# Kernel tuning notes

Hardware: AMD Instinct MI355X
Metric: run time of the kernel (lower is better)

## Reference

```python
import math
import jax, jax.numpy as jnp
from jax import lax

D_MODEL = 2048
BATCH = 8
SEQ = 2048
DEPTH = 1

GRID_W = 64
CTX_LEN = 256
HEAD_DIM = 128
N_HEADS = 8
N_KV_HEADS = 2
GROUP = N_HEADS // N_KV_HEADS
WINDOW = 128
BLOCK = 128
NBAND = -(-WINDOW // BLOCK)
BAND = (2 * NBAND + 1) * BLOCK
ROT_HALF = HEAD_DIM // 2
ROPE_BASE = 10000.0
SSM_WIDTH = D_MODEL // 4
SSM_GROUP = 16
SSM_GROUPS = SSM_WIDTH // SSM_GROUP
SSM_STATE = 64
D_FF = 4 * D_MODEL
Q_W = N_HEADS * HEAD_DIM
KV_W = N_KV_HEADS * HEAD_DIM
IN_COLS = Q_W + 2 * KV_W + SSM_WIDTH + 2 * D_MODEL
SPLIT_AT = (Q_W, Q_W + KV_W, Q_W + 2 * KV_W, Q_W + 2 * KV_W + SSM_WIDTH,
            Q_W + 2 * KV_W + SSM_WIDTH + D_MODEL)
ALPHA = (2.0 * DEPTH) ** 0.25
BETA = (8.0 * DEPTH) ** -0.25
LN_EPS = 1e-6
NEG_INF = -1e30


def layer_norm(x):
    xf = x.astype(jnp.float32)
    mu = jnp.mean(xf, -1, keepdims=True)
    var = jnp.mean(jnp.square(xf - mu), -1, keepdims=True)
    return ((xf - mu) * lax.rsqrt(var + LN_EPS)).astype(x.dtype)


def post_norm(x, g, b):
    return layer_norm(x) * g + b


def axial_rope_tables(n_tokens):
    rows = n_tokens // GRID_W
    row = jnp.repeat(jnp.arange(rows), GRID_W)
    col = jnp.tile(jnp.arange(GRID_W), rows)
    n_freq = ROT_HALF // 2
    freqs = ROPE_BASE ** (-jnp.arange(n_freq, dtype=jnp.float32) / n_freq)
    ang_r = row.astype(jnp.float32)[:, None] * freqs
    ang_c = col.astype(jnp.float32)[:, None] * freqs
    ang = jnp.concatenate([ang_r, ang_r, ang_c, ang_c], -1)
    return jnp.cos(ang), jnp.sin(ang)


def rotate_axial(x):
    h = ROT_HALF // 2
    a, b = x[..., :ROT_HALF], x[..., ROT_HALF:]
    return jnp.concatenate([-a[..., h:], a[..., :h], -b[..., h:], b[..., :h]], -1)


def apply_rope(x, cos, sin):
    cos = cos[:, None, :].astype(x.dtype)
    sin = sin[:, None, :].astype(x.dtype)
    return x * cos + rotate_axial(x) * sin


def windowed_gqa_latent(q, k, v, k_ctx, v_ctx, sink):
    bsz, n_tok = q.shape[0], q.shape[1]
    n_ctx = k_ctx.shape[1]
    nb = n_tok // BLOCK
    scale = HEAD_DIM ** -0.5
    qb = q.reshape(bsz, nb, BLOCK, N_KV_HEADS, GROUP, HEAD_DIM)

    def band(t):
        tp = jnp.pad(t, ((0, 0), (NBAND * BLOCK, NBAND * BLOCK), (0, 0), (0, 0)))
        tp = tp.reshape(bsz, nb + 2 * NBAND, BLOCK, N_KV_HEADS, HEAD_DIM)
        return jnp.concatenate([tp[:, j:j + nb] for j in range(2 * NBAND + 1)], axis=2)

    kb, vb = band(k), band(v)
    q_pos = jnp.arange(n_tok).reshape(nb, BLOCK)
    k_pos = (jnp.arange(nb)[:, None] - NBAND) * BLOCK + jnp.arange(BAND)[None, :]
    valid = ((jnp.abs(q_pos[:, :, None] - k_pos[:, None, :]) <= WINDOW)
             & (k_pos >= 0)[:, None, :] & (k_pos < n_tok)[:, None, :])
    s_loc = jnp.einsum('bnqkgd,bnjkd->bnkgqj', qb, kb, preferred_element_type=jnp.float32) * scale
    s_loc = jnp.where(valid[None, :, None, None], s_loc, NEG_INF)
    s_ctx = jnp.einsum('bnqkgd,bckd->bnkgqc', qb, k_ctx, preferred_element_type=jnp.float32) * scale
    s_sink = jnp.broadcast_to(sink.astype(jnp.float32).reshape(1, 1, N_KV_HEADS, GROUP, 1, 1),
                              s_loc.shape[:-1] + (1,))
    p = jax.nn.softmax(jnp.concatenate([s_loc, s_ctx, s_sink], -1), axis=-1).astype(v.dtype)
    out = (jnp.einsum('bnkgqj,bnjkd->bnqkgd', p[..., :BAND], vb)
           + jnp.einsum('bnkgqc,bckd->bnqkgd', p[..., BAND:BAND + n_ctx], v_ctx))
    return out.reshape(bsz, n_tok, Q_W)


def context_attention(q, k, v, sink):
    bsz, n_ctx = q.shape[0], q.shape[1]
    scale = HEAD_DIM ** -0.5
    qg = q.reshape(bsz, n_ctx, N_KV_HEADS, GROUP, HEAD_DIM)
    s = jnp.einsum('bqkgd,bckd->bkgqc', qg, k, preferred_element_type=jnp.float32) * scale
    s_sink = jnp.broadcast_to(sink.astype(jnp.float32).reshape(1, N_KV_HEADS, GROUP, 1, 1),
                              s.shape[:-1] + (1,))
    p = jax.nn.softmax(jnp.concatenate([s, s_sink], -1), axis=-1).astype(v.dtype)
    out = jnp.einsum('bkgqc,bckd->bqkgd', p[..., :n_ctx], v)
    return out.reshape(bsz, n_ctx, Q_W)


def s5_discretise(a_re, a_im, log_dt, b_re, b_im):
    lam = lax.complex(a_re.astype(jnp.float32), a_im.astype(jnp.float32))
    dt = jnp.exp(log_dt.astype(jnp.float32))[:, None]
    lam_bar = jnp.exp(lam * dt)
    b = lax.complex(b_re.astype(jnp.float32), b_im.astype(jnp.float32))
    b_bar = ((lam_bar - 1.0) / lam)[..., None] * b
    return lam_bar, b_bar


def _linear_recurrence(e1, e2):
    a1, b1 = e1
    a2, b2 = e2
    return a1 * a2, a2 * b1 + b2


def s5_scan(u, lam_bar, b_bar, reverse, s0=None):
    bu = jnp.einsum('blgh,gph->blgp', u, b_bar)
    if s0 is not None:
        edge = u.shape[1] - 1 if reverse else 0
        bu = bu.at[:, edge].add(lam_bar * s0)
    a = jnp.broadcast_to(lam_bar, bu.shape)
    _, s = lax.associative_scan(_linear_recurrence, (a, bu), reverse=reverse, axis=1)
    return s


def s5_readout(s, c_re, c_im):
    cmat = lax.complex(c_re.astype(jnp.float32), c_im.astype(jnp.float32))
    return jnp.real(jnp.einsum('blgp,ghp->blgh', s, cmat))


def s5_bidirectional(u_lat, u_ctx, a_re, a_im, log_dt, b_re, b_im, c_re, c_im, d_skip, need_ctx):
    ul = u_lat.astype(jnp.float32).reshape(u_lat.shape[0], u_lat.shape[1], SSM_GROUPS, SSM_GROUP)
    uc = u_ctx.astype(jnp.float32).reshape(u_ctx.shape[0], u_ctx.shape[1], SSM_GROUPS, SSM_GROUP)
    dsk = d_skip.astype(jnp.float32)
    y_lat = dsk * ul
    y_ctx = dsk * uc
    for direction, reverse in enumerate((False, True)):
        lam_bar, b_bar = s5_discretise(a_re[direction], a_im[direction], log_dt[direction],
                                       b_re[direction], b_im[direction])
        s_ctx = s5_scan(uc, lam_bar, b_bar, reverse)
        s_init = s_ctx[:, 0] if reverse else s_ctx[:, -1]
        s_lat = s5_scan(ul, lam_bar, b_bar, reverse, s_init)
        y_lat = y_lat + s5_readout(s_lat, c_re[direction], c_im[direction])
        if need_ctx:
            y_ctx = y_ctx + s5_readout(s_ctx, c_re[direction], c_im[direction])
    y_lat = y_lat.reshape(u_lat.shape).astype(u_lat.dtype)
    y_ctx = y_ctx.reshape(u_ctx.shape).astype(u_ctx.dtype) if need_ctx else None
    return y_lat, y_ctx


def gelu_glu(y, w_glu):
    z = jax.nn.gelu(y) @ w_glu
    return z[..., :SSM_WIDTH] * jax.nn.sigmoid(z[..., SSM_WIDTH:])


def hybrid_mixer(h_lat, h_ctx, w_in, attn_sink, a_re, a_im, log_dt, b_re, b_im, c_re, c_im, d_skip,
                 w_glu, w_attn_up, w_ssm_up, w_out, need_ctx):
    q_l, k_l, v_l, u_l, ga_l, gs_l = jnp.split(h_lat @ w_in, SPLIT_AT, axis=-1)
    q_c, k_c, v_c, u_c, ga_c, gs_c = jnp.split(h_ctx @ w_in, SPLIT_AT, axis=-1)

    def heads(t, n):
        return t.reshape(t.shape[0], t.shape[1], n, HEAD_DIM)

    cos, sin = axial_rope_tables(h_lat.shape[1])
    q_l = apply_rope(heads(q_l, N_HEADS), cos, sin)
    k_l = apply_rope(heads(k_l, N_KV_HEADS), cos, sin)
    k_c, v_c = heads(k_c, N_KV_HEADS), heads(v_c, N_KV_HEADS)
    attn_l = windowed_gqa_latent(q_l, k_l, heads(v_l, N_KV_HEADS), k_c, v_c, attn_sink)
    ssm_l, ssm_c = s5_bidirectional(u_l, u_c, a_re, a_im, log_dt, b_re, b_im, c_re, c_im, d_skip, need_ctx)

    def merge(attn, ssm, ga, gs):
        attn_d = attn @ w_attn_up
        ssm_d = gelu_glu(ssm, w_glu) @ w_ssm_up
        return (jax.nn.sigmoid(ga) * attn_d + jax.nn.sigmoid(gs) * ssm_d) @ w_out

    y_lat = merge(attn_l, ssm_l, ga_l, gs_l)
    y_ctx = None
    if need_ctx:
        attn_c = context_attention(heads(q_c, N_HEADS), k_c, v_c, attn_sink)
        y_ctx = merge(attn_c, ssm_c, ga_c, gs_c)
    return y_lat, y_ctx


def squared_relu_mlp(h, w1, b1, w2, b2):
    return jnp.square(jax.nn.relu(h @ w1 + b1)) @ w2 + b2


def setup_inputs(seed: int = 0) -> dict:
    key = jax.random.key(seed)
    ks = jax.random.split(key, 28)
    f32 = jnp.float32

    def nrm(k, shape, s):
        return jax.random.normal(k, shape, f32) * s

    G, P, HG = SSM_GROUPS, SSM_STATE, SSM_GROUP
    return {
        'x': nrm(ks[0], (BATCH, SEQ, D_MODEL), 1.0),
        'c': nrm(ks[1], (BATCH, D_MODEL), 1.0),
        'ctx': nrm(ks[2], (BATCH, CTX_LEN, D_MODEL), 1.0),
        'c_ctx': nrm(ks[3], (D_MODEL,), 1.0),
        'w_ada': nrm(ks[4], (DEPTH, D_MODEL, 6 * D_MODEL), D_MODEL ** -0.5),
        'b_ada': nrm(ks[5], (DEPTH, 6 * D_MODEL), 0.01),
        'w_in': nrm(ks[6], (DEPTH, D_MODEL, IN_COLS), D_MODEL ** -0.5),
        'attn_sink': nrm(ks[7], (DEPTH, N_HEADS), 0.5),
        'ssm_a_re': -0.5 + nrm(ks[8], (DEPTH, 2, G, P), 0.01),
        'ssm_a_im': jnp.pi * jnp.arange(P, dtype=f32) + nrm(ks[9], (DEPTH, 2, G, P), 0.01),
        'ssm_log_dt': jax.random.uniform(ks[10], (DEPTH, 2, G), f32, math.log(1e-3), math.log(1e-1)),
        'ssm_b_re': nrm(ks[11], (DEPTH, 2, G, P, HG), (2 * HG) ** -0.5),
        'ssm_b_im': nrm(ks[12], (DEPTH, 2, G, P, HG), (2 * HG) ** -0.5),
        'ssm_c_re': nrm(ks[13], (DEPTH, 2, G, HG, P), P ** -0.5),
        'ssm_c_im': nrm(ks[14], (DEPTH, 2, G, HG, P), P ** -0.5),
        'ssm_d': nrm(ks[15], (DEPTH, G, HG), 0.5),
        'w_glu': nrm(ks[16], (DEPTH, SSM_WIDTH, 2 * SSM_WIDTH), SSM_WIDTH ** -0.5),
        'w_attn_up': nrm(ks[17], (DEPTH, Q_W, D_MODEL), Q_W ** -0.5),
        'w_ssm_up': nrm(ks[18], (DEPTH, SSM_WIDTH, D_MODEL), SSM_WIDTH ** -0.5),
        'w_out': nrm(ks[19], (DEPTH, D_MODEL, D_MODEL), BETA * D_MODEL ** -0.5),
        'ln_mix_g': 1.0 + nrm(ks[20], (DEPTH, D_MODEL), 0.01),
        'ln_mix_b': nrm(ks[21], (DEPTH, D_MODEL), 0.01),
        'w_mlp1': nrm(ks[22], (DEPTH, D_MODEL, D_FF), D_MODEL ** -0.5),
        'b_mlp1': nrm(ks[23], (DEPTH, D_FF), 0.01),
        'w_mlp2': nrm(ks[24], (DEPTH, D_FF, D_MODEL), BETA * D_FF ** -0.5),
        'b_mlp2': nrm(ks[25], (DEPTH, D_MODEL), 0.01),
        'ln_mlp_g': 1.0 + nrm(ks[26], (DEPTH, D_MODEL), 0.01),
        'ln_mlp_b': nrm(ks[27], (DEPTH, D_MODEL), 0.01),
    }


def reference(x, c, ctx, c_ctx, w_ada, b_ada, w_in, attn_sink, ssm_a_re, ssm_a_im, ssm_log_dt,
              ssm_b_re, ssm_b_im, ssm_c_re, ssm_c_im, ssm_d, w_glu, w_attn_up, w_ssm_up, w_out,
              ln_mix_g, ln_mix_b, w_mlp1, b_mlp1, w_mlp2, b_mlp2, ln_mlp_g, ln_mlp_b):
    ctx_s = ctx
    for layer in range(DEPTH):
        last = layer == DEPTH - 1
# ... rest of the reference not shown
```

## Files before the change

kernel.hip:

```cpp
#include <hip/hip_runtime.h>
#include <hip/hip_cooperative_groups.h>
#include <cstdio>
#include <cstdint>
namespace cg = cooperative_groups;

#ifndef N_LAUNCH_MODE
#define N_LAUNCH_MODE 1
#endif

#ifndef PROBE_MASK
#define PROBE_MASK 0
#endif
#define LAS __attribute__((address_space(3)))
typedef unsigned short bf16_t;
typedef short bf16x8 __attribute__((ext_vector_type(8)));
typedef float f32x4 __attribute__((ext_vector_type(4)));
typedef float f32x2 __attribute__((ext_vector_type(2)));
typedef unsigned u32x4 __attribute__((ext_vector_type(4)));
typedef unsigned u32x2 __attribute__((ext_vector_type(2)));

constexpr int DM = 2048, NB = 8, SEQ = 2048, CTXL = 256, HD = 128, NH = 8;
constexpr int QW = 1024, SW = 512, INC = 6144, DFF = 8192;
constexpr int MLAT = NB * SEQ, MCTX = NB * CTXL, MALL = MLAT + MCTX;
constexpr int KROWS = SEQ + CTXL;
constexpr int S5ROWS = 1280;
constexpr float ALPHA_F = 1.189207115002721f;
constexpr float LN_EPS = 1e-6f;
constexpr float LOG2E = 1.4426950408889634f;
constexpr float QSCALE = 0.08838834764831845f * LOG2E;
constexpr int NSTEPS = 15;

constexpr size_t MiB = 1u << 20;
constexpr size_t WS_WTIN = 1 * MiB, WS_WTGLU = 25 * MiB, WS_WTAUP = 26 * MiB, WS_WTSUP = 30 * MiB, WS_WTOUT = 32 * MiB, WS_WTM1 = 40 * MiB, WS_WTM2 = 72 * MiB;
constexpr size_t WS_WMAT = 104 * MiB, WS_MMAT = 108 * MiB, WS_MOD = 116 * MiB, WS_ROPE = 117 * MiB, WS_LAMT = 117 * MiB + 512 * 1024;
constexpr size_t WS_HALL = 128 * MiB;
constexpr size_t WS_ATTN = 128 * MiB;
constexpr size_t WS_SLOC = 160 * MiB;
constexpr size_t WS_QB = 200 * MiB, WS_KB = 232 * MiB, WS_VT = 241 * MiB;
constexpr size_t WS_SACT = 250 * MiB;
constexpr size_t WS_MERG = 200 * MiB;
constexpr size_t WS_U = 266 * MiB;
constexpr size_t WS_SGA = 306 * MiB, WS_SGS = 370 * MiB;
constexpr size_t WS_SGLU = 434 * MiB;
constexpr size_t WS_HID = 128 * MiB;
constexpr size_t WS_H2 = 384 * MiB;
constexpr size_t WS_NEED = 450 * MiB;

constexpr int LDS_BYTES = 147456;

struct Params { const float* in[28]; float* out; unsigned char* ws; int lo, hi; };
#define KP ((const __attribute__((address_space(4))) Params*)__builtin_amdgcn_kernarg_segment_ptr())
__device__ __forceinline__ int lane_id() { int l; asm volatile("v_mbcnt_lo_u32_b32 %0, -1, 0\n\tv_mbcnt_hi_u32_b32 %0, -1, %0" : "=v"(l)); return l; }

__device__ __forceinline__ unsigned f2bf(float f) { unsigned u = __builtin_bit_cast(unsigned, f); return (u + 0x7fffu + ((u >> 16) & 1u)) >> 16; }
__device__ __forceinline__ unsigned pk2(float lo, float hi) { return f2bf(lo) | (f2bf(hi) << 16); }
__device__ __forceinline__ unsigned cvt_pk_bf16(float lo, float hi) { unsigned r; asm volatile("v_cvt_pk_bf16_f32 %0, %1, %2" : "=v"(r) : "v"(lo), "v"(hi)); return r; }
__device__ __forceinline__ float bflo(unsigned w) { return __builtin_bit_cast(float, w << 16); }
__device__ __forceinline__ float bfhi(unsigned w) { return __builtin_bit_cast(float, w & 0xffff0000u); }
__device__ __forceinline__ float sigmoidf_(float x) { return 1.f / (1.f + __expf(-x)); }
__device__ __forceinline__ float gelu_tanh(float x) { const float u = 1.5957691216057308f * (x + 0.044715f * x * x * x); return x * sigmoidf_(u); }
__device__ __forceinline__ float wave_sum(float v) {
#pragma unroll
    for (int o = 1; o < 64; o <<= 1) v += __shfl_xor(v, o);
    return v;
}
#define LDS_WAIT() asm volatile("s_waitcnt lgkmcnt(0)" ::: "memory")

constexpr int BM = 256, BK = 64, HALF = 128, HTB = HALF * BK * 2;
__device__ __forceinline__ int lds_byte(int r, int c) { const int st = (r >> 4) * 2 + (c >> 5), rr = r & 15, cc = c & 31, ob = rr * 64 + cc * 2; return st * 1024 + (ob ^ (((ob >> 9) & 1) << 5)); }
__device__ __forceinline__ void stage_rc(int b, int& R, int& C) { const int st = b / 1024, sb = b % 1024, swz = sb ^ (((sb >> 9) & 1) << 5); R = (st >> 1) * 16 + swz / 64; C = (st & 1) * 32 + (swz % 64) / 2; }
__device__ __forceinline__ int perm32(int rho) { const int n = rho >> 4, i = rho & 15; return 8 * (i >> 2) + 4 * n + (i & 3); }

struct Unit { int pm, pn; };
struct Gemm { const bf16_t* A; const bf16_t* Bt; int lda, ldb, K; };
struct Order {
    int mode, nM, nN, nwg, G, c;
    __device__ __forceinline__ bool next(int i, Unit& u) const {
        const int L = i * G + c; if (L >= nwg) return false;
        if (mode == 2) { const int g = L / nM, ii = L - g * nM; u.pm = g * 5 + ii; u.pn = g; return true; }
        if (mode == 1 && L >= 1536) { const int t = L - 1536; u.pm = 64 + (t >> 2); u.pn = 4 + (t & 3); return true; }
        const int nw = nM * nN; int wgid = L; { const int q = nw / 8, r = nw % 8, xcd = wgid % 8, off = wgid / 8; wgid = (xcd < r ? xcd * (q + 1) : r * (q + 1) + (xcd - r) * q) + off; }
        const int nig = 8 * nN, gid = wgid / nig, fm = gid * 8, gsz = (nM - fm) < 8 ? (nM - fm) : 8;
        u.pm = fm + ((wgid % nig) % gsz); u.pn = (wgid % nig) / gsz; return true;
    }
};

enum EpiMode { E_WIN = 0, E_S5A, E_S5C, E_GLU, E_AUP, E_SUP, E_WOUT, E_M1, E_M2 };

template <int mode> struct Epi {
    unsigned char* ws; const float* pa; const float* pb; float* outp;
    __device__ __forceinline__ void operator()(const f32x4 (&acc)[2][2][4][2], const Unit& u, int wr, int wc, int fr, int fq) const {
        const int row0 = u.pm * BM + wr * 64 + fr;
        const int cb = wc * 32 + 8 * fq;
        if constexpr (mode == E_M1) {
            bf16_t* O = (bf16_t*)(ws + WS_HID); const float* b1 = pa;
            f32x4 bv[2][2];
#pragma unroll
            for (int bj = 0; bj < 2; ++bj)
#pragma unroll
                for (int n = 0; n < 2; ++n) bv[bj][n] = *(const f32x4*)(b1 + u.pn * BM + bj * HALF + cb + 4 * n);
#pragma unroll
            for (int ai = 0; ai < 2; ++ai)
#pragma unroll
                for (int m = 0; m < 4; ++m) { bf16_t* rowp = O + (size_t)(row0 + ai * HALF + m * 16) * DFF + u.pn * BM + cb;
#pragma unroll
                    for (int bj = 0; bj < 2; ++bj) { f32x4 v0 = acc[ai][bj][m][0] + bv[bj][0], v1 = acc[ai][bj][m][1] + bv[bj][1];
#pragma unroll
                        for (int j = 0; j < 4; ++j) { const float a = fmaxf(v0[j], 0.f), b = fmaxf(v1[j], 0.f); v0[j] = a * a; v1[j] = b * b; }
                        u32x4 w; w.x = cvt_pk_bf16(v0[0], v0[1]); w.y = cvt_pk_bf16(v0[2], v0[3]); w.z = cvt_pk_bf16(v1[0], v1[1]); w.w = cvt_pk_bf16(v1[2], v1[3]);
                        *(u32x4*)(rowp + bj * HALF) = w; } }
        } else if constexpr (mode == E_M2 || mode == E_WOUT) {
            const bool m2 = (mode == E_M2);
            const float* base = m2 ? (const float*)outp : pa; float* out = outp;
            const float* mod = (const float*)(ws + WS_MOD) + (size_t)(u.pm >> 3) * 12288 + (m2 ? 10240 : 4096);
            const float* b2 = pa;
            f32x4 gv[2][2], bv[2][2];
#pragma unroll
            for (int bj = 0; bj < 2; ++bj)
#pragma unroll
                for (int n = 0; n < 2; ++n) { const int c = u.pn * BM + bj * HALF + cb + 4 * n; gv[bj][n] = *(const f32x4*)(mod + c);
                    bv[bj][n] = m2 ? *(const f32x4*)(b2 + c) : (f32x4){0.f, 0.f, 0.f, 0.f}; }
#pragma unroll
            for (int ai = 0; ai < 2; ++ai)
#pragma unroll
                for (int m = 0; m < 4; ++m) { const size_t ro = (size_t)(row0 + ai * HALF + m * 16) * DM + u.pn * BM + cb;
#pragma unroll
                    for (int bj = 0; bj < 2; ++bj)
#pragma unroll
                        for (int n = 0; n < 2; ++n) { const f32x4 xb = *(const f32x4*)(base + ro + bj * HALF + 4 * n);
                            const f32x4 v = xb * ALPHA_F + gv[bj][n] * (acc[ai][bj][m][n] + bv[bj][n]);
                            *(f32x4*)(out + ro + bj * HALF + 4 * n) = v; } }
        } else if constexpr (mode == E_AUP || mode == E_SUP) {
            const bool sup = (mode == E_SUP);
            bf16_t* MG = (bf16_t*)(ws + WS_MERG); const bf16_t* SG = (const bf16_t*)(ws + (sup ? WS_SGS : WS_SGA));
#pragma unroll
            for (int ai = 0; ai < 2; ++ai)
#pragma unroll
                for (int m = 0; m < 4; ++m) { const size_t ro = (size_t)(row0 + ai * HALF + m * 16) * DM + u.pn * BM + cb;
#pragma unroll
                    for (int bj = 0; bj < 2; ++bj) { const u32x4 g = *(const u32x4*)(SG + ro + bj * HALF);
                        f32x4 v0 = acc[ai][bj][m][0], v1 = acc[ai][bj][m][1];
                        v0[0] *= bflo(g.x); v0[1] *= bfhi(g.x); v0[2] *= bflo(g.y); v0[3] *= bfhi(g.y);
                        v1[0] *= bflo(g.z); v1[1] *= bfhi(g.z); v1[2] *= bflo(g.w); v1[3] *= bfhi(g.w);
                        if (sup) { const u32x4 o = *(const u32x4*)(MG + ro + bj * HALF);
                            v0[0] += bflo(o.x); v0[1] += bfhi(o.x); v0[2] += bflo(o.y); v0[3] += bfhi(o.y);
                            v1[0] += bflo(o.z); v1[1] += bfhi(o.z); v1[2] += bflo(o.w); v1[3] += bfhi(o.w); }
                        u32x4 w; w.x = cvt_pk_bf16(v0[0], v0[1]); w.y = cvt_pk_bf16(v0[2], v0[3]); w.z = cvt_pk_bf16(v1[0], v1[1]); w.w = cvt_pk_bf16(v1[2], v1[3]);
                        *(u32x4*)(MG + ro + bj * HALF) = w; } }
        } else if constexpr (mode == E_GLU) {
            bf16_t* O = (bf16_t*)(ws + WS_SGLU);
#pragma unroll
            for (int ai = 0; ai < 2; ++ai)
#pragma unroll
                for (int m = 0; m < 4; ++m) { bf16_t* rowp = O + (size_t)(row0 + ai * HALF + m * 16) * SW + u.pn * HALF + cb;
                    f32x4 v0, v1;
#pragma unroll
                    for (int j = 0; j < 4; ++j) { v0[j] = acc[ai][0][m][0][j] * sigmoidf_(acc[ai][1][m][0][j]); v1[j] = acc[ai][0][m][1][j] * sigmoidf_(acc[ai][1][m][1][j]); }
                    u32x4 w; w.x = cvt_pk_bf16(v0[0], v0[1]); w.y = cvt_pk_bf16(v0[2], v0[3]); w.z = cvt_pk_bf16(v1[0], v1[1]); w.w = cvt_pk_bf16(v1[2], v1[3]);
                    *(u32x4*)rowp = w; }
        } else if constexpr (mode == E_S5A) {
            float* O = (float*)(ws + WS_SLOC); const int g = u.pn, rg0 = (u.pm - 5 * g) * BM + wr * 64 + fr;
#pragma unroll
            for (int ai = 0; ai < 2; ++ai)
#pragma unroll
                for (int m = 0; m < 4; ++m) { float* rowp = O + ((size_t)g * S5ROWS + rg0 + ai * HALF + m * 16) * 256 + cb;
#pragma unroll
                    for (int bj = 0; bj < 2; ++bj)
#pragma unroll
                        for (int n = 0; n < 2; ++n) *(f32x4*)(rowp + bj * HALF + 4 * n) = acc[ai][bj][m][n]; }
        } else if constexpr (mode == E_S5C) {
            bf16_t* O = (bf16_t*)(ws + WS_SACT); const int g = u.pn, rg0 = (u.pm - 5 * g) * BM + wr * 64 + fr;
#pragma unroll
            for (int ai = 0; ai < 2; ++ai)
#pragma unroll
                for (int m = 0; m < 4; ++m) { const int rg = rg0 + ai * HALF + m * 16, b = rg >> 7, ch = rg & 127;
#pragma unroll
                    for (int bj = 0; bj < 2; ++bj) { const int t = 8 * bj + 2 * wc + (fq >> 1); const int token = b * SEQ + ch * 16 + t;
                        const f32x4 v0 = acc[ai][bj][m][0], v1 = acc[ai][bj][m][1];
                        u32x4 w; w.x = cvt_pk_bf16(gelu_tanh(v0[0]), gelu_tanh(v0[1])); w.y = cvt_pk_bf16(gelu_tanh(v0[2]), gelu_tanh(v0[3]));
                        w.z = cvt_pk_bf16(gelu_tanh(v1[0]), gelu_tanh(v1[1])); w.w = cvt_pk_bf16(gelu_tanh(v1[2]), gelu_tanh(v1[3]));
                        *(u32x4*)(O + (size_t)token * SW + g * 16 + 8 * (fq & 1)) = w; } }
        } else {
            const int pn = u.pn;
            if (pn <= 4) {
// ... 73 lines not shown
    const size_t kstep = (size_t)(BK * 2);
    const size_t hstepA = (size_t)HALF * g.lda * 2, hstepB = (size_t)HALF * g.ldb * 2;
    const size_t tstepA = 2 * hstepA, tstepB = 2 * hstepB;
    const unsigned ldsw = (unsigned)wid * 1024u;
    const int aoff = lds_byte(wr * 64 + fr, fq * 8), boff = lds_byte(wc * 32 + fr, fq * 8);
#define PG8_SA(b, h) (((b) * 2 + (h)) * HTB)
#define PG8_SB(b, h) ((4 + (b) * 2 + (h)) * HTB)
#define PG8_STAGE(bufoff, gbase, voff) do { _Pragma("unroll") for (int _i = 0; _i < 2; ++_i) \
        __builtin_amdgcn_global_load_lds((const unsigned*)((const char*)(gbase) + (voff)[_i]), (LAS unsigned*)(lds + (bufoff) + ldsw + _i * 8192), 16, 0, 0); } while (0)
#define PG8_LDA(dst, b, h) do { _Pragma("unroll") for (int m = 0; m < 4; ++m) _Pragma("unroll") for (int k = 0; k < 2; ++k) dst[m][k] = *(const LAS bf16x8*)(lds + PG8_SA(b, h) + aoff + m * 2048 + k * 1024); } while (0)
#define PG8_LDB(dst, b, h) do { _Pragma("unroll") for (int n = 0; n < 2; ++n) _Pragma("unroll") for (int k = 0; k < 2; ++k) dst[n][k] = *(const LAS bf16x8*)(lds + PG8_SB(b, h) + boff + n * 2048 + k * 1024); } while (0)
#define PG8_MMA(ai, bj, At, Bt) do { __builtin_amdgcn_s_setprio(1); _Pragma("unroll") for (int m = 0; m < 4; ++m) _Pragma("unroll") for (int n = 0; n < 2; ++n) _Pragma("unroll") for (int k = 0; k < 2; ++k) \
        acc[ai][bj][m][n] = __builtin_amdgcn_mfma_f32_16x16x32_bf16(Bt[n][k], At[m][k], acc[ai][bj][m][n], 0, 0, 0); __builtin_amdgcn_s_setprio(0); } while (0)
#define PG8_WAIT_V(n) asm volatile("s_waitcnt vmcnt(" #n ")" ::: "memory")
#define PG8_WAIT_L(n) asm volatile("s_waitcnt lgkmcnt(" #n ")" ::: "memory")
#define PG8_BAR __builtin_amdgcn_s_barrier()
#define PG8_SCHED __builtin_amdgcn_sched_barrier(0)
    Unit cur, nxt; int ui = 0;
    if (!S.next(0, cur)) return;
    f32x4 acc[2][2][4][2];
#pragma unroll
    for (int a = 0; a < 2; ++a)
#pragma unroll
        for (int b = 0; b < 2; ++b)
#pragma unroll
            for (int m = 0; m < 4; ++m)
#pragma unroll
                for (int n = 0; n < 2; ++n) acc[a][b][m][n] = (f32x4){0.f, 0.f, 0.f, 0.f};
    bf16x8 At[4][2], B0[2][2], B1[2][2];
    const char* cA = (const char*)g.A + (size_t)cur.pm * tstepA; const char* cB = (const char*)g.Bt + (size_t)cur.pn * tstepB;
    PG8_STAGE(PG8_SB(0, 0), cB, voffB); PG8_STAGE(PG8_SB(0, 1), cB + hstepB, voffB); PG8_STAGE(PG8_SA(0, 0), cA, voffA); PG8_STAGE(PG8_SA(0, 1), cA + hstepA, voffA);
    if (wr == 1) PG8_BAR;
    PG8_WAIT_V(2); PG8_BAR;
    PG8_STAGE(PG8_SB(1, 0), cB + kstep, voffB); PG8_STAGE(PG8_SA(1, 0), cA + kstep, voffA); PG8_STAGE(PG8_SB(1, 1), cB + hstepB + kstep, voffB);
    PG8_WAIT_V(6); PG8_BAR;
    for (;;) {
        const bool has_next = S.next(ui + 1, nxt);
        const char* nA = has_next ? (const char*)g.A + (size_t)nxt.pm * tstepA : cA; const char* nB = has_next ? (const char*)g.Bt + (size_t)nxt.pn * tstepB : cB;
        for (int t = 0; t < nt; t += 2) {
            const bool last = (t == nt - 2);
            const char* a1 = cA + (size_t)(t + 1) * kstep;
            const char* a2 = last ? nA : cA + (size_t)(t + 2) * kstep; const char* b2 = last ? nB : cB + (size_t)(t + 2) * kstep;
            const char* a3 = a2 + kstep; const char* b3 = b2 + kstep;
            PG8_LDB(B0, 0, 0); PG8_LDB(B1, 0, 1); PG8_SCHED; PG8_LDA(At, 0, 0); PG8_STAGE(PG8_SA(1, 1), a1 + hstepA, voffA);
            PG8_WAIT_V(8); PG8_WAIT_L(0); PG8_BAR; PG8_MMA(0, 0, At, B0); PG8_MMA(0, 1, At, B1); PG8_BAR; PG8_SCHED;
            PG8_LDA(At, 0, 1); PG8_STAGE(PG8_SB(0, 0), b2, voffB); PG8_STAGE(PG8_SB(0, 1), b2 + hstepB, voffB); PG8_STAGE(PG8_SA(0, 0), a2, voffA);
            PG8_WAIT_V(8); PG8_WAIT_L(0); PG8_BAR; PG8_MMA(1, 0, At, B0); PG8_MMA(1, 1, At, B1); PG8_BAR; PG8_SCHED;
            PG8_LDB(B0, 1, 0); PG8_LDB(B1, 1, 1); PG8_SCHED; PG8_LDA(At, 1, 0); PG8_STAGE(PG8_SA(0, 1), a2 + hstepA, voffA);
            PG8_WAIT_V(8); PG8_WAIT_L(0); PG8_BAR; PG8_MMA(0, 0, At, B0); PG8_MMA(0, 1, At, B1); PG8_BAR; PG8_SCHED;
            PG8_LDA(At, 1, 1); PG8_STAGE(PG8_SB(1, 0), b3, voffB); PG8_STAGE(PG8_SB(1, 1), b3 + hstepB, voffB); PG8_STAGE(PG8_SA(1, 0), a3, voffA);
            PG8_WAIT_V(8); PG8_WAIT_L(0); PG8_BAR; PG8_MMA(1, 0, At, B0); PG8_MMA(1, 1, At, B1); PG8_BAR; PG8_SCHED;
        }
        if (wr == 0) PG8_BAR;
        { const int l2 = lane_id(); E(acc, cur, wr, wc, l2 & 15, l2 >> 4); }
        if (!has_next) break;
#pragma unroll
        for (int a = 0; a < 2; ++a)
#pragma unroll
            for (int b = 0; b < 2; ++b)
#pragma unroll
                for (int m = 0; m < 4; ++m)
#pragma unroll
                    for (int n = 0; n < 2; ++n) acc[a][b][m][n] = (f32x4){0.f, 0.f, 0.f, 0.f};
        cur = nxt; cA = nA; cB = nB; ++ui;
        if (wr == 1) PG8_BAR;
    }
    PG8_WAIT_V(0);
    PG8_BAR;
#undef PG8_SA
#undef PG8_SB
#undef PG8_STAGE
#undef PG8_LDA
#undef PG8_LDB
#undef PG8_MMA
#undef PG8_WAIT_V
#undef PG8_WAIT_L
#undef PG8_BAR
#undef PG8_SCHED
}

__device__ __forceinline__ int src_col(int mode, int n) {
    if (mode == 1) { if (n >= 1280) return n; const int pos = n & 127, mm = pos >> 1, sec = pos & 1; const int i = mm + ((mm >= 32) ? 32 : 0); return (n & ~127) + i + 32 * sec; }
    if (mode == 2) { const int t = n >> 8, w = n & 255; return (w < 128) ? t * 128 + w : 512 + t * 128 + (w - 128); }
    return n;
}
__device__ __forceinline__ void p0_transpose_item(const float* W, int K, int N, bf16_t* WT, int mode, LAS float* scr, int item, int lane) {
    const int nblk = N / 32, kb = item / nblk, nb = item % nblk, k0 = 64 * kb, n0 = 32 * nb;
    const int sc = src_col(mode, n0 + (lane & 31));
#pragma unroll 8
    for (int i = 0; i < 32; ++i) { const int kk = 2 * i + (lane >> 5); scr[kk * 33 + (lane & 31)] = W[(size_t)(k0 + kk) * N + sc]; }
    LDS_WAIT(); asm volatile("" ::: "memory");
    const int c = lane & 7;
#pragma unroll
    for (int j = 0; j < 4; ++j) { const int n = (lane >> 3) + 8 * j; const LAS float* s = scr + (8 * c) * 33 + n;
        u32x4 o; o.x = pk2(s[0 * 33], s[1 * 33]); o.y = pk2(s[2 * 33], s[3 * 33]); o.z = pk2(s[4 * 33], s[5 * 33]); o.w = pk2(s[6 * 33], s[7 * 33]);
        *(u32x4*)(WT + (size_t)(n0 + n) * K + k0 + 8 * c) = o; }
    LDS_WAIT(); asm volatile("" ::: "memory");
}

__device__ __forceinline__ void ada_item(LAS unsigned char* lds, int item, int tid) {
    LAS float* scv = (LAS float*)lds;
    LAS float* red = (LAS float*)(lds + 73728);
    for (int i = tid; i < 9 * DM; i += 512) { const float v = (i < 8 * DM) ? KP->in[1][i] : KP->in[3][i - 8 * DM]; scv[i] = v / (1.f + __expf(-v)); }
    __syncthreads();
    const int cl = tid & 15, kg = tid >> 4, n0 = item * 64;
    const float* w = KP->in[4] + (size_t)(kg * 64) * 12288 + n0 + 4 * cl;
    f32x4 a[9];
// ... 274 lines not shown
    }
    __syncthreads();
}

__device__ __forceinline__ void step_scan(int tid) {
    if (tid >= 128) return;
    const int idx = blockIdx.x * 128 + tid; if (idx >= 32768) return;
    const int pp = idx & 63, dir = (idx >> 6) & 1, b = (idx >> 7) & 7, g = idx >> 10;
    const float* LAMT = (const float*)(KP->ws + WS_LAMT);
    const float lr = LAMT[((g * 2 + dir) * 2 + 0) * 64 + pp], li = LAMT[((g * 2 + dir) * 2 + 1) * 64 + pp];
    const float* SL = (const float*)(KP->ws + WS_SLOC) + (size_t)g * S5ROWS * 256 + dir * 128 + pp;
    bf16_t* U = (bf16_t*)(KP->ws + WS_U) + (size_t)g * S5ROWS * 512 + 256 + dir * 128 + pp;
    float sr = 0.f, si = 0.f;
    for (int c0 = 0; c0 < 144; c0 += 16) {
        float xr[16], xi[16];
#pragma unroll
        for (int q = 0; q < 16; ++q) { const int s = c0 + q; int row;
            if (s < 16) row = 1024 + b * 16 + (dir ? 15 - s : s); else row = b * 128 + (dir ? 127 - (s - 16) : (s - 16));
            xr[q] = SL[(size_t)row * 256]; xi[q] = SL[(size_t)row * 256 + 64]; }
#pragma unroll
        for (int q = 0; q < 16; ++q) { const int s = c0 + q;
            if (s >= 16) { const int row = b * 128 + (dir ? 127 - (s - 16) : (s - 16)); U[(size_t)row * 512] = (bf16_t)f2bf(sr); U[(size_t)row * 512 + 64] = (bf16_t)f2bf(si); }
            const float t = lr * sr - li * si + xr[q]; si = lr * si + li * sr + xi[q]; sr = t; }
    }
}

constexpr size_t WS_BAR = 0;
__device__ __forceinline__ void grid_bar(unsigned* ctr, unsigned target, bool leader) {
    asm volatile("s_waitcnt vmcnt(0)" ::: "memory");
    __syncthreads();
    if (leader) {
        __builtin_amdgcn_fence(__ATOMIC_RELEASE, "agent");
        asm volatile("s_waitcnt vmcnt(0)" ::: "memory");
        __hip_atomic_fetch_add(ctr, 1u, __ATOMIC_RELAXED, __HIP_MEMORY_SCOPE_AGENT);
        while (__hip_atomic_load(ctr, __ATOMIC_RELAXED, __HIP_MEMORY_SCOPE_AGENT) < target) __builtin_amdgcn_s_sleep(1);
        __builtin_amdgcn_fence(__ATOMIC_ACQUIRE, "agent");
        asm volatile("s_waitcnt vmcnt(0)" ::: "memory");
    }
    __syncthreads();
}

__global__ void __launch_bounds__(512, 2) fwd_kernel(Params p) {
    __builtin_assume(__builtin_amdgcn_workitem_id_y() == 0); __builtin_assume(__builtin_amdgcn_workitem_id_z() == 0);
    extern __shared__ __attribute__((aligned(16))) unsigned char lds_raw[];
    LAS unsigned char* lds = (LAS unsigned char*)lds_raw;
    unsigned char* ws = KP->ws;
    const int G = gridDim.x, c = blockIdx.x, lo = KP->lo, hi = KP->hi;
    const int wave_ = __builtin_amdgcn_readfirstlane(threadIdx.x >> 6);
#define TID (wave_ * 64 + lane_id())
#define IN(k) (lo <= (k) && (k) < hi)
    unsigned nbar = 0;
#define SEAM(k) do { if (IN(k) && IN((k) + 1)) { if ((k) == 0) cg::this_grid().sync(); else { ++nbar; grid_bar((unsigned*)(ws + WS_BAR), nbar * (unsigned)G, wave_ == 0 && lane_id() == 0); } } } while (0)
#define LSEAM(k) do { if (IN(k) && IN((k) + 1)) __syncthreads(); } while (0)
#define GEMM_STEP(k, MODE, Aoff, Boff, LDA, LDB, KK, OM, NM_, NN_, NWG, PA, PB, OUTP) \
    if (IN(k)) for (int rep_ = 0; rep_ <= ((PROBE_MASK >> (k)) & 1); ++rep_) { const Gemm g{(const bf16_t*)(ws + (Aoff)), (const bf16_t*)(ws + (Boff)), LDA, LDB, KK}; const Order S{OM, NM_, NN_, NWG, G, c}; \
        const Epi<MODE> E{ws, PA, PB, OUTP}; gemm_phase<MODE>(lds, g, S, E, TID); }
    if (IN(0)) for (int rep_ = 0; rep_ <= ((PROBE_MASK >> 0) & 1); ++rep_) { step_prologue(lds, TID); __syncthreads(); }
    SEAM(0);
    if (IN(1)) for (int rep_ = 0; rep_ <= ((PROBE_MASK >> 1) & 1); ++rep_) { step_ln1(TID); __syncthreads(); }
    SEAM(1);
    GEMM_STEP(2, E_WIN, WS_HALL, WS_WTIN, DM, DM, DM, 1, 64, 24, 1568, nullptr, nullptr, nullptr)
    SEAM(2);
    if (IN(3)) for (int rep_ = 0; rep_ <= ((PROBE_MASK >> 3) & 1); ++rep_) { step_attn(lds, TID); __syncthreads(); }
    LSEAM(3);
    GEMM_STEP(4, E_S5A, WS_U, WS_WMAT, 512, 256, 256, 2, 5, 1, 160, nullptr, nullptr, nullptr)
    SEAM(4);
    if (IN(5)) for (int rep_ = 0; rep_ <= ((PROBE_MASK >> 5) & 1); ++rep_) { step_scan(TID); __syncthreads(); }
    SEAM(5);
    GEMM_STEP(6, E_S5C, WS_U, WS_MMAT, 512, 512, 512, 2, 4, 1, 128, nullptr, nullptr, nullptr)
    SEAM(6);
    GEMM_STEP(7, E_GLU, WS_SACT, WS_WTGLU, SW, SW, SW, 0, 64, 4, 256, nullptr, nullptr, nullptr)
    SEAM(7);
    GEMM_STEP(8, E_AUP, WS_ATTN, WS_WTAUP, QW, QW, QW, 0, 64, 8, 512, nullptr, nullptr, nullptr)
    LSEAM(8);
    GEMM_STEP(9, E_SUP, WS_SGLU, WS_WTSUP, SW, SW, SW, 0, 64, 8, 512, nullptr, nullptr, nullptr)
    SEAM(9);
    GEMM_STEP(10, E_WOUT, WS_MERG, WS_WTOUT, DM, DM, DM, 0, 64, 8, 512, KP->in[0], nullptr, KP->out)
    SEAM(10);
    if (IN(11)) step_ln2(TID);
    SEAM(11);
    GEMM_STEP(12, E_M1, WS_H2, WS_WTM1, DM, DM, DM, 0, 64, 32, 2048, KP->in[23], nullptr, nullptr)
    SEAM(12);
    GEMM_STEP(13, E_M2, WS_HID, WS_WTM2, DFF, DFF, DFF, 0, 64, 8, 512, KP->in[25], nullptr, KP->out)
    SEAM(13);
    if (IN(14)) step_ln3(TID);
#undef IN
#undef TID
#undef SEAM
#undef LSEAM
#undef GEMM_STEP
}

extern "C" void kernel_launch(void* const* d_in, const int* in_sizes, int n_in, void* d_out, int out_size, void* d_ws, size_t ws_size, hipStream_t stream) {
    static int grid = 0;
    if (grid == 0) {
        if (n_in != 28 || out_size != MLAT * DM || ws_size < WS_NEED) { fprintf(stderr, "kernel_launch: unexpected shapes (n_in %d out %d ws %zu)\n", n_in, out_size, ws_size); grid = -1; return; }
        int dev = 0, cus = 0, per_cu = 0;
        hipGetDevice(&dev); hipDeviceGetAttribute(&cus, hipDeviceAttributeMultiprocessorCount, dev);
        if (hipFuncSetAttribute((const void*)fwd_kernel, hipFuncAttributeMaxDynamicSharedMemorySize, LDS_BYTES) != hipSuccess) { fprintf(stderr, "kernel_launch: hipFuncSetAttribute failed\n"); grid = -1; return; }
        if (hipOccupancyMaxActiveBlocksPerMultiprocessor(&per_cu, (const void*)fwd_kernel, 512, LDS_BYTES) != hipSuccess || per_cu < 1) { fprintf(stderr, "kernel_launch: occupancy query gives %d\n", per_cu); (void)hipGetLastError(); per_cu = 1; }
        grid = cus;
        if (grid <= 0) grid = 256;
    }
    if (grid < 0) return;
    Params p{};
    for (int i = 0; i < 28; ++i) p.in[i] = (const float*)d_in[i];
    p.out = (float*)d_out; p.ws = (unsigned char*)d_ws;
#if N_LAUNCH_MODE == 1
    if (hipMemsetAsync((char*)d_ws + WS_BAR, 0, 256, stream) != hipSuccess) { fprintf(stderr, "kernel_launch: memset failed\n"); return; }
    p.lo = 0; p.hi = NSTEPS;
    void* args[] = {&p};
    hipError_t e = hipLaunchCooperativeKernel((const void*)fwd_kernel, dim3(grid), dim3(512), args, LDS_BYTES, stream);
    if (e != hipSuccess) fprintf(stderr, "cooperative launch failed: %s (grid %d)\n", hipGetErrorString(e), grid);
#else
    for (int st = 0; st < NSTEPS; ++st) {
        p.lo = st; p.hi = st + 1;
        hipLaunchKernelGGL(fwd_kernel, dim3(grid), dim3(512), LDS_BYTES, stream, p);
    }
#endif
}
```

Measured before the change: 2.195 ms.

## Fuse DeepNorm post-LN and second adaLN into output and MLP2 GEMM epilogues

Adds a new tile order in which every workgroup owns one 256-row panel slice across all 8 column tiles. Per-row LayerNorm statistics are then computed inside the W_out and MLP2 GEMM epilogues using cross-workgroup partial sums (Chan-style merge) exchanged through a workspace buffer and atomic counters. This removes the separate ln2/ln3 passes and one grid barrier, and writes the post-norm output and the modulated bf16 MLP input directly from registers. In exchange, workgroups spin-wait on each other inside the epilogue, which relies on all 256 workgroups being co-resident, so the path is enabled only when the grid has exactly 256 workgroups.

```diff
diff --git a/kernel.hip b/kernel.hip
--- a/kernel.hip
+++ b/kernel.hip
@@ -44,6 +44,10 @@
 constexpr size_t WS_SGLU = 434 * MiB;
 constexpr size_t WS_HID = 128 * MiB;
 constexpr size_t WS_H2 = 384 * MiB;
+constexpr size_t WS_XBUF = 118 * MiB;
+constexpr size_t WS_CNT = 4096;
+constexpr size_t WS_CTL_BYTES = 65536;
+constexpr int XL_OFF = 131072;
 constexpr size_t WS_NEED = 450 * MiB;
 
 constexpr int LDS_BYTES = 147456;
@@ -78,6 +82,7 @@
     __device__ __forceinline__ bool next(int i, Unit& u) const {
         const int L = i * G + c; if (L >= nwg) return false;
         if (mode == 2) { const int g = L / nM, ii = L - g * nM; u.pm = g * 5 + ii; u.pn = g; return true; }
+        if (mode == 3) { const int x = c & 7, j = c >> 3; u.pm = 8 * x + 4 * i + (j & 3); u.pn = j >> 2; return true; }
         if (mode == 1 && L >= 1536) { const int t = L - 1536; u.pm = 64 + (t >> 2); u.pn = 4 + (t & 3); return true; }
         const int nw = nM * nN; int wgid = L; { const int q = nw / 8, r = nw % 8, xcd = wgid % 8, off = wgid / 8; wgid = (xcd < r ? xcd * (q + 1) : r * (q + 1) + (xcd - r) * q) + off; }
         const int nig = 8 * nN, gid = wgid / nig, fm = gid * 8, gsz = (nM - fm) < 8 ? (nM - fm) : 8;
@@ -85,11 +90,64 @@
     }
 };
 
-enum EpiMode { E_WIN = 0, E_S5A, E_S5C, E_GLU, E_AUP, E_SUP, E_WOUT, E_M1, E_M2 };
+enum EpiMode { E_WIN = 0, E_S5A, E_S5C, E_GLU, E_AUP, E_SUP, E_WOUT, E_M1, E_M2, E_WOUTF, E_M2F };
+
+
+__device__ __forceinline__ void panel_stats(const f32x4 (&v)[2][2][4][2], int pm, int pn, int wr, int wc, int fr, int fq, LAS unsigned char* lds, int wid, int lane,
+                                            unsigned long long* xbuf, unsigned* cnt) {
+    LAS f32x2* P = (LAS f32x2*)(lds + XL_OFF);
+    LAS f32x2* S = (LAS f32x2*)(lds + XL_OFF + 8192);
+#pragma unroll
+    for (int ai = 0; ai < 2; ++ai)
+#pragma unroll
+        for (int m = 0; m < 4; ++m) {
+            float s = 0.f;
+#pragma unroll
+            for (int bj = 0; bj < 2; ++bj)
+#pragma unroll
+                for (int n = 0; n < 2; ++n) { const f32x4 x = v[ai][bj][m][n]; s += (x[0] + x[1]) + (x[2] + x[3]); }
+            s += __shfl_xor(s, 16); s += __shfl_xor(s, 32);
+            const float mw = s * (1.0f / 64.0f); float q = 0.f;
+#pragma unroll
+            for (int bj = 0; bj < 2; ++bj)
+#pragma unroll
+                for (int n = 0; n < 2; ++n) { const f32x4 d = v[ai][bj][m][n] - mw; q += (d[0] * d[0] + d[1] * d[1]) + (d[2] * d[2] + d[3] * d[3]); }
+            q += __shfl_xor(q, 16); q += __shfl_xor(q, 32);
+            if (fq == 0) P[(ai * HALF + wr * 64 + m * 16 + fr) * 4 + wc] = (f32x2){mw, q};
+            __builtin_amdgcn_sched_barrier(0);
+        }
+    asm volatile("s_waitcnt lgkmcnt(0)" ::: "memory"); __builtin_amdgcn_s_barrier(); asm volatile("" ::: "memory");
+    const int row = wid * 32 + (lane & 31);
+    if (lane < 32) {
+        const f32x2 a = P[row * 4 + 0], b = P[row * 4 + 1], c = P[row * 4 + 2], d = P[row * 4 + 3];
+        const float mt = (a.x + b.x + c.x + d.x) * 0.25f;
+        const float da = a.x - mt, db = b.x - mt, dc = c.x - mt, dd = d.x - mt;
+        const float m2 = (a.y + b.y) + (c.y + d.y) + 64.0f * ((da * da + db * db) + (dc * dc + dd * dd));
+        unsigned long long* slot = xbuf + ((size_t)(pm * BM + row) * 8 + pn);
+        __hip_atomic_store(slot, ((unsigned long long)__builtin_bit_cast(unsigned, m2) << 32) | __builtin_bit_cast(unsigned, mt), __ATOMIC_RELAXED, __HIP_MEMORY_SCOPE_AGENT);
+    }
+    asm volatile("s_waitcnt vmcnt(0)" ::: "memory");
+    if (lane == 0) __hip_atomic_fetch_add(cnt + 64 * pm, 1u, __ATOMIC_RELAXED, __HIP_MEMORY_SCOPE_AGENT);
+    if (wid == 0) {
+        while ((unsigned)__builtin_amdgcn_readfirstlane(__hip_atomic_load(cnt + 64 * pm, __ATOMIC_RELAXED, __HIP_MEMORY_SCOPE_AGENT)) < 64u) __builtin_amdgcn_s_sleep(2);
+        __builtin_amdgcn_fence(__ATOMIC_ACQUIRE, "agent");
+    }
+    asm volatile("s_waitcnt vmcnt(0) lgkmcnt(0)" ::: "memory"); __builtin_amdgcn_s_barrier(); asm volatile("" ::: "memory");
+    if (lane < 32) {
+        const unsigned long long* slot = xbuf + (size_t)(pm * BM + row) * 8; float mt[8], m2[8]; float ms = 0.f;
+#pragma unroll
+        for (int t = 0; t < 8; ++t) { const unsigned long long w = __hip_atomic_load(slot + t, __ATOMIC_RELAXED, __HIP_MEMORY_SCOPE_AGENT); mt[t] = __builtin_bit_cast(float, (unsigned)w); m2[t] = __builtin_bit_cast(float, (unsigned)(w >> 32)); ms += mt[t]; }
+        const float mean = ms * 0.125f; float q = 0.f;
+#pragma unroll
+        for (int t = 0; t < 8; ++t) { const float dm = mt[t] - mean; q += m2[t] + 256.0f * dm * dm; }
+        S[row] = (f32x2){mean, rsqrtf(q * (1.0f / DM) + LN_EPS)};
+    }
+    asm volatile("s_waitcnt lgkmcnt(0)" ::: "memory"); __builtin_amdgcn_s_barrier(); asm volatile("" ::: "memory");
+}
 
 template <int mode> struct Epi {
-    unsigned char* ws; const float* pa; const float* pb; float* outp;
-    __device__ __forceinline__ void operator()(const f32x4 (&acc)[2][2][4][2], const Unit& u, int wr, int wc, int fr, int fq) const {
+    unsigned char* ws; const float* pa; const float* pb; const float* pc; float* outp;
+    __device__ __forceinline__ void operator()(f32x4 (&acc)[2][2][4][2], const Unit& u, int wr, int wc, int fr, int fq, LAS unsigned char* lds, int wid, int lane) const {
         const int row0 = u.pm * BM + wr * 64 + fr;
         const int cb = wc * 32 + 8 * fq;
         if constexpr (mode == E_M1) {
@@ -130,6 +188,62 @@
                         for (int n = 0; n < 2; ++n) { const f32x4 xb = *(const f32x4*)(base + ro + bj * HALF + 4 * n);
                             const f32x4 v = xb * ALPHA_F + gv[bj][n] * (acc[ai][bj][m][n] + bv[bj][n]);
                             *(f32x4*)(out + ro + bj * HALF + 4 * n) = v; } }
+        } else if constexpr (mode == E_WOUTF || mode == E_M2F) {
+            constexpr bool m2 = (mode == E_M2F);
+            const float* base = m2 ? (const float*)outp : pa; float* out = outp;
+            const float* mod = (const float*)(ws + WS_MOD) + (size_t)(u.pm >> 3) * 12288;
+            const float* gate = mod + (m2 ? 10240 : 4096);
+            const float* lg = pb;
+            const int c0 = u.pn * BM + cb;
+#define MEMFENCE() do { asm volatile("" ::: "memory"); __builtin_amdgcn_sched_barrier(0); } while (0)
+#define OPQ(p) asm volatile("" : "+v"(p))
+#pragma unroll
+            for (int bj = 0; bj < 2; ++bj)
+#pragma unroll
+                for (int n = 0; n < 2; ++n) { const int c = c0 + bj * HALF + 4 * n; const f32x4 gv = *(const f32x4*)(gate + c);
+                    f32x4 bv = {0.f, 0.f, 0.f, 0.f}; if (m2) bv = *(const f32x4*)(pa + c);
+                    const float* rp = base + (size_t)row0 * DM + c; OPQ(rp);
+#pragma unroll
+                    for (int ai = 0; ai < 2; ++ai) {
+#pragma unroll
+                        for (int m = 0; m < 4; ++m) { const f32x4 xb = *(const f32x4*)rp; rp += (m == 3 ? 80 : 16) * DM; OPQ(rp);
+                            acc[ai][bj][m][n] = xb * ALPHA_F + gv * (acc[ai][bj][m][n] + bv); OPQ(acc[ai][bj][m][n]); }
+                        MEMFENCE(); } }
+            unsigned long long* xb0 = (unsigned long long*)(ws + WS_XBUF) + (size_t)(m2 ? 2 : 0) * MLAT * 8;
+            unsigned* cn0 = (unsigned*)(ws + WS_CNT) + (size_t)(m2 ? 2 : 0) * 64 * 64;
+            panel_stats(acc, u.pm, u.pn, wr, wc, fr, fq, lds, wid, lane, xb0, cn0);
+            const LAS f32x2* S = (const LAS f32x2*)(lds + XL_OFF + 8192);
+            const int rl0 = wr * 64 + fr;
+#pragma unroll
+            for (int bj = 0; bj < 2; ++bj)
+#pragma unroll
+                for (int n = 0; n < 2; ++n) { const int c = c0 + bj * HALF + 4 * n; const f32x4 lgv = *(const f32x4*)(lg + c), lbv = *(const f32x4*)(pc + c);
+                    float* op = out + (size_t)row0 * DM + c; OPQ(op);
+#pragma unroll
+                    for (int ai = 0; ai < 2; ++ai) {
+#pragma unroll
+                        for (int m = 0; m < 4; ++m) { const f32x2 st = S[rl0 + ai * HALF + m * 16];
+                            const f32x4 o = (acc[ai][bj][m][n] - st.x) * st.y * lgv + lbv;
+                            acc[ai][bj][m][n] = o; *(f32x4*)op = o; op += (m == 3 ? 80 : 16) * DM; OPQ(op); }
+                        MEMFENCE(); } }
+            if constexpr (!m2) {
+                panel_stats(acc, u.pm, u.pn, wr, wc, fr, fq, lds, wid, lane, xb0 + (size_t)MLAT * 8, cn0 + 64 * 64);
+#pragma unroll
+                for (int bj = 0; bj < 2; ++bj) { const int c = c0 + bj * HALF;
+                    const f32x4 sc0 = *(const f32x4*)(mod + 4 * DM + c) + 1.f, sc1 = *(const f32x4*)(mod + 4 * DM + c + 4) + 1.f, sh0 = *(const f32x4*)(mod + 3 * DM + c), sh1 = *(const f32x4*)(mod + 3 * DM + c + 4);
+                    bf16_t* hp = (bf16_t*)(ws + WS_H2) + (size_t)row0 * DM + c; OPQ(hp);
+#pragma unroll
+                    for (int ai = 0; ai < 2; ++ai) {
+#pragma unroll
+                        for (int m = 0; m < 4; ++m) { const f32x2 st = S[rl0 + ai * HALF + m * 16];
+                            const f32x4 h0 = (acc[ai][bj][m][0] - st.x) * st.y * sc0 + sh0;
+                            const f32x4 h1 = (acc[ai][bj][m][1] - st.x) * st.y * sc1 + sh1;
+                            u32x4 w; w.x = cvt_pk_bf16(h0[0], h0[1]); w.y = cvt_pk_bf16(h0[2], h0[3]); w.z = cvt_pk_bf16(h1[0], h1[1]); w.w = cvt_pk_bf16(h1[2], h1[3]);
+                            *(u32x4*)hp = w; hp += (m == 3 ? 80 : 16) * DM; OPQ(hp); }
+                        MEMFENCE(); } }
+            }
+#undef OPQ
+#undef MEMFENCE
         } else if constexpr (mode == E_AUP || mode == E_SUP) {
             const bool sup = (mode == E_SUP);
             bf16_t* MG = (bf16_t*)(ws + WS_MERG); const bf16_t* SG = (const bf16_t*)(ws + (sup ? WS_SGS : WS_SGA));
@@ -309,7 +423,7 @@
             PG8_WAIT_V(8); PG8_WAIT_L(0); PG8_BAR; PG8_MMA(1, 0, At, B0); PG8_MMA(1, 1, At, B1); PG8_BAR; PG8_SCHED;
         }
         if (wr == 0) PG8_BAR;
-        { const int l2 = lane_id(); E(acc, cur, wr, wc, l2 & 15, l2 >> 4); }
+        { const int l2 = lane_id(); E(acc, cur, wr, wc, l2 & 15, l2 >> 4, lds, wid, l2); }
         if (!has_next) break;
 #pragma unroll
         for (int a = 0; a < 2; ++a)
@@ -690,38 +804,41 @@
     unsigned nbar = 0;
 #define SEAM(k) do { if (IN(k) && IN((k) + 1)) { if ((k) == 0) cg::this_grid().sync(); else { ++nbar; grid_bar((unsigned*)(ws + WS_BAR), nbar * (unsigned)G, wave_ == 0 && lane_id() == 0); } } } while (0)
 #define LSEAM(k) do { if (IN(k) && IN((k) + 1)) __syncthreads(); } while (0)
-#define GEMM_STEP(k, MODE, Aoff, Boff, LDA, LDB, KK, OM, NM_, NN_, NWG, PA, PB, OUTP) \
+#define GEMM_STEP(k, MODE, Aoff, Boff, LDA, LDB, KK, OM, NM_, NN_, NWG, PA, PB, PC, OUTP) \
     if (IN(k)) for (int rep_ = 0; rep_ <= ((PROBE_MASK >> (k)) & 1); ++rep_) { const Gemm g{(const bf16_t*)(ws + (Aoff)), (const bf16_t*)(ws + (Boff)), LDA, LDB, KK}; const Order S{OM, NM_, NN_, NWG, G, c}; \
-        const Epi<MODE> E{ws, PA, PB, OUTP}; gemm_phase<MODE>(lds, g, S, E, TID); }
+        const Epi<MODE> E{ws, PA, PB, PC, OUTP}; gemm_phase<MODE>(lds, g, S, E, TID); }
     if (IN(0)) for (int rep_ = 0; rep_ <= ((PROBE_MASK >> 0) & 1); ++rep_) { step_prologue(lds, TID); __syncthreads(); }
     SEAM(0);
     if (IN(1)) for (int rep_ = 0; rep_ <= ((PROBE_MASK >> 1) & 1); ++rep_) { step_ln1(TID); __syncthreads(); }
     SEAM(1);
-    GEMM_STEP(2, E_WIN, WS_HALL, WS_WTIN, DM, DM, DM, 1, 64, 24, 1568, nullptr, nullptr, nullptr)
+    GEMM_STEP(2, E_WIN, WS_HALL, WS_WTIN, DM, DM, DM, 1, 64, 24, 1568, nullptr, nullptr, nullptr, nullptr)
     SEAM(2);
     if (IN(3)) for (int rep_ = 0; rep_ <= ((PROBE_MASK >> 3) & 1); ++rep_) { step_attn(lds, TID); __syncthreads(); }
     LSEAM(3);
-    GEMM_STEP(4, E_S5A, WS_U, WS_WMAT, 512, 256, 256, 2, 5, 1, 160, nullptr, nullptr, nullptr)
+    GEMM_STEP(4, E_S5A, WS_U, WS_WMAT, 512, 256, 256, 2, 5, 1, 160, nullptr, nullptr, nullptr, nullptr)
     SEAM(4);
     if (IN(5)) for (int rep_ = 0; rep_ <= ((PROBE_MASK >> 5) & 1); ++rep_) { step_scan(TID); __syncthreads(); }
     SEAM(5);
-    GEMM_STEP(6, E_S5C, WS_U, WS_MMAT, 512, 512, 512, 2, 4, 1, 128, nullptr, nullptr, nullptr)
+    GEMM_STEP(6, E_S5C, WS_U, WS_MMAT, 512, 512, 512, 2, 4, 1, 128, nullptr, nullptr, nullptr, nullptr)
     SEAM(6);
-    GEMM_STEP(7, E_GLU, WS_SACT, WS_WTGLU, SW, SW, SW, 0, 64, 4, 256, nullptr, nullptr, nullptr)
+    GEMM_STEP(7, E_GLU, WS_SACT, WS_WTGLU, SW, SW, SW, 0, 64, 4, 256, nullptr, nullptr, nullptr, nullptr)
     SEAM(7);
-    GEMM_STEP(8, E_AUP, WS_ATTN, WS_WTAUP, QW, QW, QW, 0, 64, 8, 512, nullptr, nullptr, nullptr)
+    GEMM_STEP(8, E_AUP, WS_ATTN, WS_WTAUP, QW, QW, QW, 0, 64, 8, 512, nullptr, nullptr, nullptr, nullptr)
     LSEAM(8);
-    GEMM_STEP(9, E_SUP, WS_SGLU, WS_WTSUP, SW, SW, SW, 0, 64, 8, 512, nullptr, nullptr, nullptr)
+    GEMM_STEP(9, E_SUP, WS_SGLU, WS_WTSUP, SW, SW, SW, 0, 64, 8, 512, nullptr, nullptr, nullptr, nullptr)
     SEAM(9);
-    GEMM_STEP(10, E_WOUT, WS_MERG, WS_WTOUT, DM, DM, DM, 0, 64, 8, 512, KP->in[0], nullptr, KP->out)
+    const bool fused = (N_LAUNCH_MODE == 1) && (G == 256);
+    if (fused) { GEMM_STEP(10, E_WOUTF, WS_MERG, WS_WTOUT, DM, DM, DM, 3, 64, 8, 512, KP->in[0], KP->in[20], KP->in[21], KP->out) }
+    else { GEMM_STEP(10, E_WOUT, WS_MERG, WS_WTOUT, DM, DM, DM, 0, 64, 8, 512, KP->in[0], nullptr, nullptr, KP->out) }
     SEAM(10);
-    if (IN(11)) step_ln2(TID);
-    SEAM(11);
-    GEMM_STEP(12, E_M1, WS_H2, WS_WTM1, DM, DM, DM, 0, 64, 32, 2048, KP->in[23], nullptr, nullptr)
+    if (!fused) { if (IN(11)) step_ln2(TID);
+    SEAM(11); }
+    GEMM_STEP(12, E_M1, WS_H2, WS_WTM1, DM, DM, DM, 0, 64, 32, 2048, KP->in[23], nullptr, nullptr, nullptr)
     SEAM(12);
-    GEMM_STEP(13, E_M2, WS_HID, WS_WTM2, DFF, DFF, DFF, 0, 64, 8, 512, KP->in[25], nullptr, KP->out)
+    if (fused) { GEMM_STEP(13, E_M2F, WS_HID, WS_WTM2, DFF, DFF, DFF, 3, 64, 8, 512, KP->in[25], KP->in[26], KP->in[27], KP->out) }
+    else { GEMM_STEP(13, E_M2, WS_HID, WS_WTM2, DFF, DFF, DFF, 0, 64, 8, 512, KP->in[25], nullptr, nullptr, KP->out)
     SEAM(13);
-    if (IN(14)) step_ln3(TID);
+    if (IN(14)) step_ln3(TID); }
 #undef IN
 #undef TID
 #undef SEAM
@@ -745,7 +862,7 @@
     for (int i = 0; i < 28; ++i) p.in[i] = (const float*)d_in[i];
     p.out = (float*)d_out; p.ws = (unsigned char*)d_ws;
 #if N_LAUNCH_MODE == 1
-    if (hipMemsetAsync((char*)d_ws + WS_BAR, 0, 256, stream) != hipSuccess) { fprintf(stderr, "kernel_launch: memset failed\n"); return; }
+    if (hipMemsetAsync((char*)d_ws + WS_BAR, 0, WS_CTL_BYTES, stream) != hipSuccess) { fprintf(stderr, "kernel_launch: memset failed\n"); return; }
     p.lo = 0; p.hi = NSTEPS;
     void* args[] = {&p};
     hipError_t e = hipLaunchCooperativeKernel((const void*)fwd_kernel, dim3(grid), dim3(512), args, LDS_BYTES, stream);
```

After: 2.096 ms. 1.05x faster.
